# Kernel tuning notes

Measured on AMD Instinct MI355X. Metric: run time of the kernel, lower is better.

The kernel has to match this reference:

```python
import math, functools
import jax, jax.numpy as jnp
from jax import lax

D_MODEL = 1024
BATCH = 16
SEQ = 2048
DEPTH = 2
DEC_BATCH = 8
DEC_SEQ = 32
PAST_LEN = 2048

CHUNK = 64
LEFT_CHUNKS = 8
BAND_PAST = LEFT_CHUNKS * CHUNK
BAND = BAND_PAST + CHUNK
D_ATTN = D_MODEL // 2
HEAD_DIM = 64
N_HEADS = D_ATTN // HEAD_DIM
REL_CLIP = 128
N_REL = 2 * REL_CLIP + 1
D_POOL = D_MODEL // 2
POOL_WINDOWS = (2, 4, 8, 16)
N_POOL_GRP = len(POOL_WINDOWS)
POOL_GRP = D_POOL // N_POOL_GRP
POOL_PAD = max(POOL_WINDOWS) - 1
N_BRANCH = 2
IN_COLS = D_POOL + 3 * D_ATTN + N_BRANCH * D_MODEL
D_FF = 2816
CONV_W = 3
PLE_DIM = 256
EPS = 1e-6
NEG_INF = -1e30


def rmsnorm(x, g):
    xf = x.astype(jnp.float32)
    y = xf * lax.rsqrt(jnp.mean(xf * xf, axis=-1, keepdims=True) + EPS)
    return (y * g.astype(jnp.float32)).astype(x.dtype)


def pool_mixer(u, buf, pos0, w_grp, scale):
    B, L, _ = u.shape
    full = jnp.concatenate([buf, u], axis=1)
    ff = full.astype(jnp.float32)
    cs = jnp.concatenate([jnp.zeros_like(ff[:, :1]), jnp.cumsum(ff, axis=1)], axis=1)
    pos = pos0 + jnp.arange(L, dtype=jnp.int32)
    means = []
    for g, w in enumerate(POOL_WINDOWS):
        sl = slice(g * POOL_GRP, (g + 1) * POOL_GRP)
        end = cs[:, POOL_PAD + 1:POOL_PAD + 1 + L, sl]
        start = cs[:, POOL_PAD + 1 - w:POOL_PAD + 1 - w + L, sl]
        cnt = jnp.minimum(pos + 1, w).astype(jnp.float32)[None, :, None]
        means.append((end - start) / cnt)
    d = (jnp.concatenate(means, axis=-1) - u.astype(jnp.float32)).astype(u.dtype)
    d = d.reshape(B, L, N_POOL_GRP, POOL_GRP)
    y = jnp.einsum('blgc,gcd->blgd', d, w_grp).reshape(B, L, D_POOL) * scale
    return y, full[:, -POOL_PAD:]


def band_attend(q, k, v, q_pos, k_pos, k_valid, rel_bias):
    s = jnp.einsum('bqhd,bkhd->bhqk', q, k).astype(jnp.float32) * (HEAD_DIM ** -0.5)
    rel = jnp.clip(q_pos[:, None] - k_pos[None, :], -REL_CLIP, REL_CLIP) + REL_CLIP
    s = s + rel_bias[:, rel].astype(jnp.float32)[None]
    s = jnp.where(k_valid[None, None, None, :], s, NEG_INF)
    p = jax.nn.softmax(s, axis=-1)
    return jnp.einsum('bhqk,bkhd->bqhd', p.astype(v.dtype), v)


def chunk_attention_prompt(q, k, v, rel_bias):
    B, L, H, Dh = q.shape
    n_chunks = L // CHUNK
    pad = jnp.zeros((B, BAND_PAST, H, Dh), k.dtype)
    k_pad = jnp.concatenate([pad, k], axis=1)
    v_pad = jnp.concatenate([pad, v], axis=1)

    def one_chunk(c):
        start = c * CHUNK
        q_c = lax.dynamic_slice_in_dim(q, start, CHUNK, axis=1)
        k_b = lax.dynamic_slice_in_dim(k_pad, start, BAND, axis=1)
        v_b = lax.dynamic_slice_in_dim(v_pad, start, BAND, axis=1)
        q_pos = start + jnp.arange(CHUNK, dtype=jnp.int32)
        k_pos = start - BAND_PAST + jnp.arange(BAND, dtype=jnp.int32)
        return band_attend(q_c, k_b, v_b, q_pos, k_pos, k_pos >= 0, rel_bias)

    out = lax.map(one_chunk, jnp.arange(n_chunks, dtype=jnp.int32))
    out = jnp.moveaxis(out, 0, 1).reshape(B, L, H * Dh)
    keep = min(BAND_PAST, L)
    return out, k[:, L - keep:], v[:, L - keep:]


def chunk_attention_sample(q, k, v, cache_k, cache_v, rel_bias):
    B, L, H, Dh = q.shape
    n_c = cache_k.shape[1]
    k_all = jnp.concatenate([cache_k, k], axis=1)
    v_all = jnp.concatenate([cache_v, v], axis=1)
    q_pos = PAST_LEN + jnp.arange(L, dtype=jnp.int32)
    k_pos = jnp.concatenate([PAST_LEN - n_c + jnp.arange(n_c, dtype=jnp.int32), q_pos])
    out = band_attend(q, k_all, v_all, q_pos, k_pos, k_pos >= 0, rel_bias).reshape(B, L, H * Dh)
    return out, k, v


def conv_ffn(h, buf, w_up, w_dw, b_dw, w_down):
    L = h.shape[1]
    up = h @ w_up
    a, b = jnp.split(up, 2, axis=-1)
    full = jnp.concatenate([buf, a], axis=1)
    conv = b_dw + sum(full[:, t:t + L] * w_dw[t] for t in range(CONV_W))
    y = (jax.nn.gelu(conv) * b) @ w_down
    return y, full[:, -(CONV_W - 1):]


def trunk_layer(x, p_i, pool_buf, conv_buf, pos0, attn_fn, lw):
    (g_mix, w_in, b_gate, w_pool_grp, pool_scale, w_pool_proj, w_attn_proj, w_out,
     g_ffn, w_up, w_dw, b_dw, w_down, g_ple, w_ple, w_ple_gate) = lw
    B, L, _ = x.shape
    h = rmsnorm(x, g_mix)
    z = h @ w_in
    u, q, k, v, gl = jnp.split(
        z, [D_POOL, D_POOL + D_ATTN, D_POOL + 2 * D_ATTN, D_POOL + 3 * D_ATTN], axis=-1)
    g_pool, g_attn = jnp.split(jax.nn.sigmoid(gl + b_gate), 2, axis=-1)
    pool_out, new_pool = pool_mixer(u, pool_buf, pos0, w_pool_grp, pool_scale)
    attn_out, new_k, new_v = attn_fn(q.reshape(B, L, N_HEADS, HEAD_DIM),
                                     k.reshape(B, L, N_HEADS, HEAD_DIM),
                                     v.reshape(B, L, N_HEADS, HEAD_DIM))
    merged = g_pool * (pool_out @ w_pool_proj) + g_attn * (attn_out @ w_attn_proj)
    x = x + merged @ w_out
    ffn_out, new_conv = conv_ffn(rmsnorm(x, g_ffn), conv_buf, w_up, w_dw, b_dw, w_down)
    x = x + ffn_out
    x = x + (p_i @ w_ple) * jax.nn.sigmoid(rmsnorm(x, g_ple) @ w_ple_gate)
    return x, new_pool, new_k, new_v, new_conv


def setup_inputs(seed: int = 0) -> dict:
    key = jax.random.key(seed)
    ks = jax.random.split(key, 32)

    def nrm(k, shape, scale=1.0):
        return jax.random.normal(k, shape, jnp.float32) * scale

    n_cache_att = min(BAND_PAST, PAST_LEN)
    return {
        "x_prompt": nrm(ks[0], (BATCH, SEQ, D_MODEL)),
        "x_sample": nrm(ks[1], (DEC_BATCH, DEC_SEQ, D_MODEL)),
        "cache_pool": nrm(ks[2], (DEPTH, DEC_BATCH, POOL_PAD, D_POOL)),
        "cache_k": nrm(ks[3], (DEPTH, DEC_BATCH, n_cache_att, N_HEADS, HEAD_DIM)),
        "cache_v": nrm(ks[4], (DEPTH, DEC_BATCH, n_cache_att, N_HEADS, HEAD_DIM)),
        "cache_ffn_conv": nrm(ks[5], (DEPTH, DEC_BATCH, CONV_W - 1, D_FF)),
        "p_prompt": nrm(ks[6], (DEPTH, BATCH, SEQ, PLE_DIM)),
        "p_sample": nrm(ks[7], (DEPTH, DEC_BATCH, DEC_SEQ, PLE_DIM)),
        "g_mix": 1.0 + nrm(ks[8], (DEPTH, D_MODEL), 0.02),
        "w_in": nrm(ks[9], (DEPTH, D_MODEL, IN_COLS), D_MODEL ** -0.5),
        "b_gate": nrm(ks[10], (DEPTH, N_BRANCH * D_MODEL), 0.02),
        "w_pool_grp": nrm(ks[11], (DEPTH, N_POOL_GRP, POOL_GRP, POOL_GRP), POOL_GRP ** -0.5),
        "pool_scale": 1.0 + nrm(ks[12], (DEPTH, D_POOL), 0.02),
        "rel_bias": nrm(ks[13], (DEPTH, N_HEADS, N_REL), 0.5),
        "w_pool_proj": nrm(ks[14], (DEPTH, D_POOL, D_MODEL), D_POOL ** -0.5),
        "w_attn_proj": nrm(ks[15], (DEPTH, D_ATTN, D_MODEL), D_ATTN ** -0.5),
        "w_out": nrm(ks[16], (DEPTH, D_MODEL, D_MODEL), D_MODEL ** -0.5),
        "g_ffn": 1.0 + nrm(ks[17], (DEPTH, D_MODEL), 0.02),
        "w_up": nrm(ks[18], (DEPTH, D_MODEL, 2 * D_FF), D_MODEL ** -0.5),
        "w_dw": nrm(ks[19], (DEPTH, CONV_W, D_FF), CONV_W ** -0.5),
        "b_dw": nrm(ks[20], (DEPTH, D_FF), 0.02),
        "w_down": nrm(ks[21], (DEPTH, D_FF, D_MODEL), D_FF ** -0.5),
        "g_ple": 1.0 + nrm(ks[22], (DEPTH, D_MODEL), 0.02),
        "w_ple": nrm(ks[23], (DEPTH, PLE_DIM, D_MODEL), PLE_DIM ** -0.5),
        "w_ple_gate": nrm(ks[24], (DEPTH, D_MODEL, D_MODEL), D_MODEL ** -0.5),
        "g_final": 1.0 + nrm(ks[25], (D_MODEL,), 0.02),
    }


def reference(x_prompt, x_sample, cache_pool, cache_k, cache_v, cache_ffn_conv, p_prompt, p_sample,
              g_mix, w_in, b_gate, w_pool_grp, pool_scale, rel_bias, w_pool_proj, w_attn_proj, w_out,
              g_ffn, w_up, w_dw, b_dw, w_down, g_ple, w_ple, w_ple_gate, g_final):
    xp, xs = x_prompt, x_sample
    B = xp.shape[0]
    pool_p, k_p, v_p, conv_p = [], [], [], []
    pool_s, k_s, v_s, conv_s = [], [], [], []
    for i in range(DEPTH):
        lw = (g_mix[i], w_in[i], b_gate[i], w_pool_grp[i], pool_scale[i], w_pool_proj[i],
              w_attn_proj[i], w_out[i], g_ffn[i], w_up[i], w_dw[i], b_dw[i], w_down[i],
              g_ple[i], w_ple[i], w_ple_gate[i])
        xp, a1, a2, a3, a4 = trunk_layer(
            xp, p_prompt[i],
            jnp.zeros((B, POOL_PAD, D_POOL), xp.dtype),
            jnp.zeros((B, CONV_W - 1, D_FF), xp.dtype),
            0,
            functools.partial(chunk_attention_prompt, rel_bias=rel_bias[i]),
            lw)
        pool_p.append(a1); k_p.append(a2); v_p.append(a3); conv_p.append(a4)
        xs, b1, b2, b3, b4 = trunk_layer(
            xs, p_sample[i], cache_pool[i], cache_ffn_conv[i], PAST_LEN,
            functools.partial(chunk_attention_sample, cache_k=cache_k[i], cache_v=cache_v[i],
                              rel_bias=rel_bias[i]),
            lw)
        pool_s.append(b1); k_s.append(b2); v_s.append(b3); conv_s.append(b4)
    y_prompt = rmsnorm(xp, g_final)
    y_sample = rmsnorm(xs, g_final)
    new_pool_prompt = jnp.stack(pool_p)
    new_k_prompt = jnp.stack(k_p)
    new_v_prompt = jnp.stack(v_p)
    new_conv_prompt = jnp.stack(conv_p)
    new_pool_sample = jnp.stack(pool_s)
    new_k_sample = jnp.stack(k_s)
    new_v_sample = jnp.stack(v_s)
    new_conv_sample = jnp.stack(conv_s)
    return (y_prompt, y_sample, new_pool_prompt, new_k_prompt, new_v_prompt, new_conv_prompt,
            new_pool_sample, new_k_sample, new_v_sample, new_conv_sample)
```

## Files before the change

kernel.hip:

```cpp
#include <hip/hip_runtime.h>
#include <hip/hip_cooperative_groups.h>
#include <cstdio>
#include <cstdint>
namespace cg = cooperative_groups;
namespace pg8 {
#define PG8_LAS __attribute__((address_space(3)))
typedef unsigned short bf16_t;
typedef short bf16x8 __attribute__((ext_vector_type(8)));
typedef float f32x4 __attribute__((ext_vector_type(4)));
typedef unsigned u32x4 __attribute__((ext_vector_type(4)));
constexpr int BM = 256, BK = 64, HALF = 128, HTB = HALF * BK * 2  , STAGE_BYTES = 8 * HTB, NXCD = 8, WGM = 8;

__host__ __device__ __forceinline__ int lds_byte(int r, int c) { const int st = (r >> 4) * 2 + (c >> 5), rr = r & 15, cc = c & 31, ob = rr * 64 + cc * 2; return st * 1024 + (ob ^ (((ob >> 9) & 1) << 5)); }
__host__ __device__ __forceinline__ void stage_rc(int b, int& R, int& C) { const int st = b / 1024, sb = b % 1024, swz = sb ^ (((sb >> 9) & 1) << 5); R = (st >> 1) * 16 + swz / 64; C = (st & 1) * 32 + (swz % 64) / 2; }
__host__ __device__ __forceinline__ int perm32(int rho) { const int n = rho >> 4, i = rho & 15; return 8 * (i >> 2) + 4 * n + (i & 3); }

struct Unit { int pm, pn; };
struct Gemm { const bf16_t* A; const bf16_t* Bt; int M, N, K; };

struct StaticOrder {
    int nM, nN, nwg, G, c;
    __host__ __device__ void init(int M, int N, int G_, int c_) { nM = M / BM; nN = N / BM; nwg = nM * nN; G = G_; c = c_; }
    __host__ __device__ bool next(int i, Unit& u) const {
        const long L = (long)i * G + c; if (L >= nwg) return false;
// ... 16 lines not shown
constexpr size_t MiB = 1u << 20;
constexpr size_t WL_IN = 0, WL_C = 8 * MiB, WL_AP = 9 * MiB, WL_OUT = 10 * MiB, WL_UP = 12 * MiB, WL_DOWN = 23 * MiB, WL_PLE = 29 * MiB  , WL_PG = 30 * MiB, WL_SIZE = 32 * MiB;
static_assert(WL_DOWN + (size_t)1024 * 2816 * 2 <= WL_PLE && WL_UP + (size_t)5632 * 1024 * 2 <= WL_DOWN, "weights map");
constexpr size_t WS_W = 1 * MiB;
constexpr size_t WS_HB = WS_W + 2 * WL_SIZE;
constexpr size_t WS_R = WS_HB + 65 * MiB;
constexpr size_t R_U = 0, R_Q = 33 * MiB, R_K = 66 * MiB, R_VT = 99 * MiB, R_G = 131 * MiB, R_D = 260 * MiB, R_KS = 293 * MiB, R_VTS = 298 * MiB;
constexpr size_t R_A = 0, R_ACT = 178 * MiB;
constexpr size_t R_PB = 0, R_T = 17 * MiB, R_HB3 = 82 * MiB;
constexpr size_t R_STG = 303 * MiB, R_STG2 = 357 * MiB;
constexpr size_t R_MG = 303 * MiB;
constexpr size_t WS_END = WS_R + 368 * MiB;
static_assert((size_t)MT * 2816 * 2 <= 178 * MiB && (size_t)MT * 2048 * 2 <= 129 * MiB && (size_t)MT * 512 * 2 <= 33 * MiB && (size_t)MT * 1024 * 2 <= 65 * MiB, "ws map");
static_assert(WS_END <= 512 * MiB, "ws budget");

constexpr size_t S_POOLP = 0, S_KP = 16 * 15 * 512, S_VP = S_KP + (size_t)16 * 512 * 512, S_POOLS = S_VP + (size_t)16 * 512 * 512, S_KS = S_POOLS + 8 * 15 * 512, S_VS = S_KS + 8 * 32 * 512, S_END = S_VS + 8 * 32 * 512;
constexpr size_t S_CONVP = 0, S_CONVS = 16 * 2 * 2816, S_CEND = S_CONVS + 8 * 2 * 2816;
typedef float f32x2 __attribute__((ext_vector_type(2)));
__device__ __forceinline__ unsigned cvt_pk_bf16(float lo, float hi) { unsigned r; asm volatile("v_cvt_pk_bf16_f32 %0, %1, %2" : "=v"(r) : "v"(lo), "v"(hi)); return r; }
__device__ __forceinline__ float bflo(unsigned u) { return __uint_as_float(u << 16); }
__device__ __forceinline__ float bfhi(unsigned u) { return __uint_as_float(u & 0xffff0000u); }
__device__ __forceinline__ float sigmoidf_(float x) { return __builtin_amdgcn_rcpf(1.0f + __builtin_amdgcn_exp2f(-1.4426950408889634f * x)); }
__device__ __forceinline__ float gelu_tanh(float x) { const float u = 1.5957691216057308f * x * (1.0f + 0.044715f * x * x); return x * sigmoidf_(u); }
__device__ __forceinline__ u32x4 pack8(const f32x4 a, const f32x4 b) { u32x4 w; w.x = cvt_pk_bf16(a[0], a[1]); w.y = cvt_pk_bf16(a[2], a[3]); w.z = cvt_pk_bf16(b[0], b[1]); w.w = cvt_pk_bf16(b[2], b[3]); return w; }
__device__ __forceinline__ void unpack8(const u32x4 w, f32x4& a, f32x4& b) { a = (f32x4){bflo(w.x), bfhi(w.x), bflo(w.y), bfhi(w.y)}; b = (f32x4){bflo(w.z), bfhi(w.z), bflo(w.w), bfhi(w.w)}; }

#define EPI_LOOP_BEGIN asm volatile("" : "+v"(fr), "+v"(fq));     \
    _Pragma("unroll") for (int ai = 0; ai < 2; ++ai) _Pragma("unroll") for (int m = 0; m < 4; ++m) { const int row = u.pm * BM + ai * HALF + wr * 64 + m * 16 + fr; \
    _Pragma("unroll") for (int bj = 0; bj < 2; ++bj) { const int c = u.pn * BM + bj * HALF + wc * 32 + 8 * fq; f32x4 v0 = acc[ai][bj][m][0], v1 = acc[ai][bj][m][1];
#define EPI_LOOP_END } asm volatile("" ::: "memory"); }

struct EpiG1 {
    static constexpr bool PERM = true, AFTER_DRAIN = false;
    unsigned char* wsb; const float* bgate; int layer;
    __device__ __forceinline__ void operator()(const f32x4 (&acc)[2][2][4][2], const Unit& u, int wr, int wc, int fr, int fq) const {
        const int kind = u.pn < 8 ? (u.pn >> 1) : 4; const bool samp = u.pm >= MP / BM;
        unsigned char* wsb = this->wsb; asm volatile("" : "+s"(wsb));
        bf16_t* const U = (bf16_t*)(wsb + WS_R + R_U); bf16_t* const Q = (bf16_t*)(wsb + WS_R + R_Q); bf16_t* const Kp = (bf16_t*)(wsb + WS_R + R_K); bf16_t* const Vtp = (bf16_t*)(wsb + WS_R + R_VT);
        bf16_t* const Ks = (bf16_t*)(wsb + WS_R + R_KS); bf16_t* const Vts = (bf16_t*)(wsb + WS_R + R_VTS); bf16_t* const G = (bf16_t*)(wsb + WS_R + R_G); float* const out = (float*)(wsb + WS_R + R_STG);
        EPI_LOOP_BEGIN
            int b, t; if (samp) { const int rs = row - MP; b = rs >> 5; t = rs & 31; } else { b = row >> 11; t = row & 2047; }
            if (kind == 0) {
                *(u32x4*)(U + (size_t)row * 512 + c) = pack8(v0, v1);
                if (!samp) { if (t >= SEQ - 15) { float* o = out + S_POOLP + ((size_t)b * 15 + (t - (SEQ - 15))) * 512 + c; *(f32x4*)o = v0; *(f32x4*)(o + 4) = v1; } }
                else { if (t >= DSEQ - 15) { float* o = out + S_POOLS + ((size_t)b * 15 + (t - (DSEQ - 15))) * 512 + c; *(f32x4*)o = v0; *(f32x4*)(o + 4) = v1; } }
            } else if (kind == 1) {
                *(u32x4*)(Q + (size_t)row * 512 + (c - 512)) = pack8(v0 * 0.125f, v1 * 0.125f);
            } else if (kind == 2) {
                const int ck = c - 1024;
                if (!samp) { *(u32x4*)(Kp + (size_t)row * 512 + ck) = pack8(v0, v1);
                    if (t >= SEQ - 512) { float* o = out + S_KP + ((size_t)b * 512 + (t - (SEQ - 512))) * 512 + ck; *(f32x4*)o = v0; *(f32x4*)(o + 4) = v1; } }
                else { *(u32x4*)(Ks + ((size_t)b * KS_ROWS + KCACHE + t) * 512 + ck) = pack8(v0, v1);
                    float* o = out + S_KS + ((size_t)b * 32 + t) * 512 + ck; *(f32x4*)o = v0; *(f32x4*)(o + 4) = v1; }
            } else if (kind == 3) {
                const int cv = c - 1536, h = cv >> 6, d0 = cv & 63; const u32x4 w = pack8(v0, v1);
                bf16_t* vb; size_t pitch;
                if (!samp) { vb = Vtp + ((size_t)(b * 8 + h) * 64 + d0) * SEQ + t; pitch = SEQ;
                    if (t >= SEQ - 512) { float* o = out + S_VP + ((size_t)b * 512 + (t - (SEQ - 512))) * 512 + cv; *(f32x4*)o = v0; *(f32x4*)(o + 4) = v1; } }
                else { vb = Vts + ((size_t)(b * 8 + h) * 64 + d0) * KS_ROWS + KCACHE + t; pitch = KS_ROWS;
                    float* o = out + S_VS + ((size_t)b * 32 + t) * 512 + cv; *(f32x4*)o = v0; *(f32x4*)(o + 4) = v1; }
                vb[0 * pitch] = (bf16_t)(w.x & 0xffffu); vb[1 * pitch] = (bf16_t)(w.x >> 16); vb[2 * pitch] = (bf16_t)(w.y & 0xffffu); vb[3 * pitch] = (bf16_t)(w.y >> 16);
                vb[4 * pitch] = (bf16_t)(w.z & 0xffffu); vb[5 * pitch] = (bf16_t)(w.z >> 16); vb[6 * pitch] = (bf16_t)(w.w & 0xffffu); vb[7 * pitch] = (bf16_t)(w.w >> 16);
            } else {
                const int cgt = c - 2048; const f32x4 b0 = *(const f32x4*)(bgate + cgt), b1 = *(const f32x4*)(bgate + cgt + 4);
                v0 = v0 + b0; v1 = v1 + b1;
                _Pragma("unroll") for (int j = 0; j < 4; ++j) { v0[j] = sigmoidf_(v0[j]); v1[j] = sigmoidf_(v1[j]); }
                *(u32x4*)(G + (size_t)row * 2048 + cgt) = pack8(v0, v1);
            }
        EPI_LOOP_END
    }
};
template <int MODE> struct EpiGate {
    static constexpr bool PERM = true, AFTER_DRAIN = false;
    bf16_t* O; int ldc; const bf16_t* G; int goff;
    __device__ __forceinline__ void operator()(const f32x4 (&acc)[2][2][4][2], const Unit& u, int wr, int wc, int fr, int fq) const {
        EPI_LOOP_BEGIN
            bf16_t* op = O + (size_t)row * ldc + c;
            if (MODE >= 1) { f32x4 g0, g1; unpack8(*(const u32x4*)(G + (size_t)row * 2048 + goff + c), g0, g1); v0 = v0 * g0; v1 = v1 * g1; }
            if (MODE == 2) { f32x4 p0, p1; unpack8(*(const u32x4*)op, p0, p1); v0 = v0 + p0; v1 = v1 + p1; }
            *(u32x4*)op = pack8(v0, v1);
        EPI_LOOP_END
    }
};
struct EpiRes {
    static constexpr bool PERM = true, AFTER_DRAIN = false;
    const float* bp; const float* bs; float* X;
    __device__ __forceinline__ void operator()(const f32x4 (&acc)[2][2][4][2], const Unit& u, int wr, int wc, int fr, int fq) const {
        const float* base = u.pm >= MP / BM ? bs - (size_t)MP * DM : bp;
        asm volatile("" : "+v"(fr), "+v"(fq));
        const size_t off0 = (size_t)(u.pm * BM + wr * 64 + fr) * DM + u.pn * BM + wc * 32 + 8 * fq;
        f32x4 cur[2][2], nxt[2][2];
#pragma unroll
        for (int bj = 0; bj < 2; ++bj) { cur[bj][0] = *(const f32x4*)(base + off0 + bj * HALF); cur[bj][1] = *(const f32x4*)(base + off0 + bj * HALF + 4); }
#pragma unroll
        for (int it = 0; it < 8; ++it) { const int ai = it >> 2, m = it & 3; const size_t off = off0 + (size_t)(ai * HALF + m * 16) * DM;
            if (it < 7) { const size_t offn = off0 + (size_t)(((it + 1) >> 2) * HALF + ((it + 1) & 3) * 16) * DM;
#pragma unroll
                for (int bj = 0; bj < 2; ++bj) { nxt[bj][0] = *(const f32x4*)(base + offn + bj * HALF); nxt[bj][1] = *(const f32x4*)(base + offn + bj * HALF + 4); } }
#pragma unroll
            for (int bj = 0; bj < 2; ++bj) { *(f32x4*)(X + off + bj * HALF) = cur[bj][0] + acc[ai][bj][m][0]; *(f32x4*)(X + off + bj * HALF + 4) = cur[bj][1] + acc[ai][bj][m][1]; }
#pragma unroll
            for (int bj = 0; bj < 2; ++bj) { cur[bj][0] = nxt[bj][0]; cur[bj][1] = nxt[bj][1]; }
            asm volatile("" ::: "memory"); }
    }
};
struct EpiPle {
    static constexpr bool PERM = true, AFTER_DRAIN = false;
    const bf16_t* T; float* X;
    __device__ __forceinline__ void operator()(const f32x4 (&acc)[2][2][4][2], const Unit& u, int wr, int wc, int fr, int fq) const {
        EPI_LOOP_BEGIN
            const size_t off = (size_t)row * DM + c; f32x4 t0, t1; unpack8(*(const u32x4*)(T + off), t0, t1);
            f32x4 x0 = *(const f32x4*)(X + off), x1 = *(const f32x4*)(X + off + 4);
            _Pragma("unroll") for (int j = 0; j < 4; ++j) { x0[j] += t0[j] * sigmoidf_(v0[j]); x1[j] += t1[j] * sigmoidf_(v1[j]); }
            *(f32x4*)(X + off) = x0; *(f32x4*)(X + off + 4) = x1;
        EPI_LOOP_END
    }
};
struct EpiUpA {
    static constexpr bool PERM = true, AFTER_DRAIN = false;
    bf16_t* A; float* out; int layer;
    __device__ __forceinline__ void operator()(const f32x4 (&acc)[2][2][4][2], const Unit& u, int wr, int wc, int fr, int fq) const {
        const bool samp = u.pm >= MP / BM;
        EPI_LOOP_BEGIN
            *(u32x4*)(A + (size_t)row * DFF + c) = pack8(v0, v1);
            if (!samp) { const int b = row >> 11, t = row & 2047; if (t >= SEQ - 2) { float* o = out + S_CONVP + ((size_t)b * 2 + (t - (SEQ - 2))) * DFF + c; *(f32x4*)o = v0; *(f32x4*)(o + 4) = v1; } }
            else { const int rs = row - MP, b = rs >> 5, t = rs & 31; if (t >= DSEQ - 2) { float* o = out + S_CONVS + ((size_t)b * 2 + (t - (DSEQ - 2))) * DFF + c; *(f32x4*)o = v0; *(f32x4*)(o + 4) = v1; } }
        EPI_LOOP_END
    }
};
struct EpiUpB {
    static constexpr bool PERM = true, AFTER_DRAIN = false;
    const bf16_t* A; bf16_t* ACT; const float* wdw; const float* bdw; const float* cconv;
    __device__ __forceinline__ void operator()(const f32x4 (&acc)[2][2][4][2], const Unit& u, int wr, int wc, int fr, int fq) const {
        const bool samp = u.pm >= MP / BM;
        EPI_LOOP_BEGIN
            int b, t; if (samp) { const int rs = row - MP; b = rs >> 5; t = rs & 31; } else { b = row >> 11; t = row & 2047; }
            const bf16_t* ap = A + (size_t)row * DFF + c;
            f32x4 a00, a01, a10, a11, a20, a21;
            unpack8(*(const u32x4*)ap, a00, a01);
            if (t >= 1) unpack8(*(const u32x4*)(ap - DFF), a10, a11);
            else if (samp) { const float* cp = cconv + ((size_t)b * 2 + 1) * DFF + c; a10 = *(const f32x4*)cp; a11 = *(const f32x4*)(cp + 4); }
            else { a10 = (f32x4){0.f, 0.f, 0.f, 0.f}; a11 = a10; }
            if (t >= 2) unpack8(*(const u32x4*)(ap - 2 * DFF), a20, a21);
            else if (samp) { const float* cp = cconv + ((size_t)b * 2 + t) * DFF + c; a20 = *(const f32x4*)cp; a21 = *(const f32x4*)(cp + 4); }
            else { a20 = (f32x4){0.f, 0.f, 0.f, 0.f}; a21 = a20; }
            const f32x4 w00 = *(const f32x4*)(wdw + c), w01 = *(const f32x4*)(wdw + c + 4), w10 = *(const f32x4*)(wdw + DFF + c), w11 = *(const f32x4*)(wdw + DFF + c + 4),
                        w20 = *(const f32x4*)(wdw + 2 * DFF + c), w21 = *(const f32x4*)(wdw + 2 * DFF + c + 4), bb0 = *(const f32x4*)(bdw + c), bb1 = *(const f32x4*)(bdw + c + 4);
            f32x4 s0 = bb0 + w00 * a20 + w10 * a10 + w20 * a00, s1 = bb1 + w01 * a21 + w11 * a11 + w21 * a01;
            _Pragma("unroll") for (int j = 0; j < 4; ++j) { s0[j] = gelu_tanh(s0[j]) * v0[j]; s1[j] = gelu_tanh(s1[j]) * v1[j]; }
            *(u32x4*)(ACT + (size_t)row * DFF + c) = pack8(s0, s1);
        EPI_LOOP_END
    }
};

template <class Epi, class Sched, bool ALIGN_EPI = false, bool SP2 = false>
__device__ __forceinline__ void gemm_phase(PG8_LAS unsigned char* lds, const Gemm g, const Sched& S, const Epi& E) {
    int tid_ = threadIdx.x; asm volatile("" : "+v"(tid_));
    const int tid = tid_, wid = __builtin_amdgcn_readfirstlane(tid >> 6), lane = tid & 63, wr = wid >> 2, wc = wid & 3, fr = lane & 15, fq = lane >> 4;
    int K_ = g.K; if (g.K < 512) asm volatile("" : "+s"(K_));
// ... 415 lines not shown
        bf16_t* op = O + (size_t)row * 1024 + col;
        if (MODE >= 1) v *= bflo(G[(size_t)row * 2048 + goff + col]);
        if (MODE == 2) v += bflo(*op);
        *op = (bf16_t)(cvt_pk_bf16(v, 0.f) & 0xffffu);
    }
};
struct SRes { const float* base; float* Xo; __device__ __forceinline__ void operator()(int row, int col, float v) const { const size_t o = (size_t)row * DM + col; Xo[o] = base[o] + v; } };
struct SPle { const bf16_t* T; float* Xo; __device__ __forceinline__ void operator()(int row, int col, float v) const { const size_t o = (size_t)row * DM + col; Xo[o] += bflo(T[o]) * sigmoidf_(v); } };
template <class F>
__device__ __forceinline__ void small_gemm(LAS unsigned char* lds, const bf16_t* A, const bf16_t* Bt, int K, const F& f) {
    int tid_ = threadIdx.x; asm volatile("" : "+v"(tid_));
    const int tid = tid_, lane = tid & 63, wave = __builtin_amdgcn_readfirstlane(tid >> 6), r = lane & 31, hi = lane >> 5, kw = K >> 3;
    LAS float* red = (LAS float*)lds;
    for (int tile = blockIdx.x; tile < 256; tile += gridDim.x) {
        const int half = (tile >> 3) & 1, q = (tile & 7) + 8 * (tile >> 4), r0 = MP + (q >> 4) * 32, c0 = (2 * (q & 15) + half) * 32;
        const bf16_t* ap = A + (size_t)(r0 + r) * K + wave * kw + 8 * hi; const bf16_t* bp = Bt + (size_t)(c0 + r) * K + wave * kw + 8 * hi;
        f32x16 acc;
#pragma unroll
        for (int i = 0; i < 16; ++i) acc[i] = 0.f;
#pragma unroll 2
        for (int k = 0; k < kw; k += 16) acc = __builtin_amdgcn_mfma_f32_32x32x16_bf16(*(const bf16x8*)(ap + k), *(const bf16x8*)(bp + k), acc, 0, 0, 0);
#pragma unroll
        for (int i = 0; i < 16; ++i) red[(wave * 16 + i) * 64 + lane] = acc[i];
        __syncthreads();
#pragma unroll
        for (int h = 0; h < 2; ++h) { const int e = tid + 512 * h, i = e >> 6, ln = e & 63; float v = 0.f;
#pragma unroll
            for (int w = 0; w < 8; ++w) v += red[w * 1024 + e];
            f(r0 + (i & 3) + 8 * (i >> 2) + 4 * (ln >> 5), c0 + (ln & 31), v); }
        __syncthreads();
    }
}

__device__ __forceinline__ void convert_weights(LAS unsigned char* lds, int l, int vw, int nvw, int wave, int lane, int it_lo = 0, int it_hi = 1 << 30, bool do_fold = true) {
    LAS float* scr = (LAS float*)(lds + wave * 16384);
    constexpr int I_IN = 16 * 128, I_AP = 8 * 32, I_OUT = 16 * 32, I_UP = 16 * 176, I_DOWN = 44 * 32, I_PLE = 4 * 32, I_PG = 16 * 32;
    constexpr int I_LAYER = I_IN + I_AP + I_OUT + I_UP + I_DOWN + I_PLE + I_PG;
    unsigned char* wl = (unsigned char*)ARG(27) + WS_W + (size_t)l * WL_SIZE;
    const int nfold = (do_fold && nvw > 1024) ? 256 : 0;
    const int it_end = it_hi < I_LAYER ? it_hi : I_LAYER;
    if (vw >= nfold) for (int it = it_lo + vw - nfold; it < it_end; it += nvw - nfold) { int rr = it;
        if (rr < I_IN) { transpose_item(w_in + (size_t)l * 1024 * 4096, 1024, 4096, (bf16_t*)(wl + WL_IN), scr, rr, lane); continue; } rr -= I_IN;
        if (rr < I_AP) { transpose_item(w_attn_proj + (size_t)l * 512 * 1024, 512, 1024, (bf16_t*)(wl + WL_AP), scr, rr, lane); continue; } rr -= I_AP;
        if (rr < I_OUT) { transpose_item(w_out + (size_t)l * 1024 * 1024, 1024, 1024, (bf16_t*)(wl + WL_OUT), scr, rr, lane); continue; } rr -= I_OUT;
        if (rr < I_UP) { transpose_item(w_up + (size_t)l * 1024 * 5632, 1024, 5632, (bf16_t*)(wl + WL_UP), scr, rr, lane); continue; } rr -= I_UP;
        if (rr < I_DOWN) { transpose_item(w_down + (size_t)l * 2816 * 1024, 2816, 1024, (bf16_t*)(wl + WL_DOWN), scr, rr, lane); continue; } rr -= I_DOWN;
        if (rr < I_PLE) { transpose_item(w_ple + (size_t)l * 256 * 1024, 256, 1024, (bf16_t*)(wl + WL_PLE), scr, rr, lane); continue; } rr -= I_PLE;
        transpose_item(w_ple_gate + (size_t)l * 1024 * 1024, 1024, 1024, (bf16_t*)(wl + WL_PG), scr, rr, lane);
    }
    if (do_fold && (vw < nfold || nfold == 0)) for (int it = vw; it < 256; it += (nfold ? nfold : nvw))
        fold_item(w_pool_grp + (size_t)l * 4 * 128 * 128, pool_scale + l * 512, w_pool_proj + (size_t)l * 512 * 1024, (bf16_t*)(wl + WL_C), it, lane);
}

template <int L, int STEP>
__device__ __forceinline__ void layer_body(LAS unsigned char* lds) {
    constexpr int l = L;
    const int G = gridDim.x, ngw = G * NWAVES, ngt = G * NTHREADS;
#define ws ((unsigned char*)ARG(27))
#define out ((float*)ARG(26))
#define X out

#define WLP(off) ((const bf16_t*)(ws + WS_W + (size_t)l * WL_SIZE + (off)))
#define Win_t WLP(WL_IN)
#define Wc_t WLP(WL_C)
#define Wap_t WLP(WL_AP)
#define Wout_t WLP(WL_OUT)
#define Wup_t WLP(WL_UP)
#define Wdown_t WLP(WL_DOWN)
#define Wple_t WLP(WL_PLE)
#define Wpg_t WLP(WL_PG)
        if (RUNP(1))
        {
        FRESH_IDS();
        norm_rows_bf16(l == 0 ? x_prompt : X, l == 0 ? x_sample : X + (size_t)MP * DM, g_mix + l * DM, HB, gw, ngw, lane);
            const float* ck = cache_k + (size_t)l * DBATCH * KCACHE * 512; const float* cv = cache_v + (size_t)l * DBATCH * KCACHE * 512;
            for (int i = gtid; i < DBATCH * KCACHE * 64; i += ngt) { const int b = i >> 15, rem = i & 32767, rw = rem >> 6, c8 = (rem & 63) * 8;
                const float* s = ck + ((size_t)b * KCACHE + rw) * 512 + c8; const f32x4 a = *(const f32x4*)s, bq = *(const f32x4*)(s + 4);
                *(u32x4*)(Ksb + ((size_t)b * KS_ROWS + rw) * 512 + c8) = pack8(a, bq); }
            for (int it = gw; it < DBATCH * 8 * 64; it += ngw) { const int b = it >> 9, h = (it >> 6) & 7, p0 = (it & 63) * 8;
                float v[8];
#pragma unroll
                for (int j = 0; j < 8; ++j) v[j] = cv[((size_t)b * KCACHE + p0 + j) * 512 + h * 64 + lane];
                u32x4 o; o.x = pk2(v[0], v[1]); o.y = pk2(v[2], v[3]); o.z = pk2(v[4], v[5]); o.w = pk2(v[6], v[7]);
                *(u32x4*)(Vtsb + ((size_t)(b * 8 + h) * 64 + lane) * KS_ROWS + p0) = o; }
        }
        GRID_SYNC();
        if (RUNP(2))
        { Gemm g{HB, Win_t, MT, 4096, 1024}; StaticOrder S; S.init(MT, 4096, G, (int)blockIdx.x);
          EpiG1 E{ws, b_gate + l * 2048, l};
          gemm_phase<EpiG1, StaticOrder, true, true>(lds, g, S, E);
          if (l == 0 && STEP < 0) {
              constexpr int nwg = (MT / 256) * 16; int busy = nwg - ((nwg - 1) / G) * G; if (busy >= G) busy = 0;
              if ((int)blockIdx.x >= busy) { FRESH_IDS(); const int vw_ = ((int)blockIdx.x - busy) * NWAVES + wave, nvw_ = (G - busy) * NWAVES;
                  convert_weights(lds, 0, vw_, nvw_, wave, lane, 16 * 128 + 8 * 32 + 16 * 32, 1 << 30, false);
                  convert_weights(lds, 1, vw_, nvw_, wave, lane); } } }
        GRID_SYNC();
        if (RUNP(3))
        {
            FRESH_IDS();
            {
                const float* stg = (const float*)RP(R_STG);
                const size_t so[6] = {S_POOLP, S_KP, S_VP, S_POOLS, S_KS, S_VS}, oo[6] = {O_POOLP, O_KP, O_VP, O_POOLS, O_KS, O_VS}, nn[6] = {S_KP - S_POOLP, S_VP - S_KP, S_POOLS - S_VP, S_KS - S_POOLS, S_VS - S_KS, S_END - S_VS};
#pragma unroll
                for (int k = 0; k < 6; ++k) for (size_t i = (size_t)gtid * 4; i < nn[k]; i += (size_t)ngt * 4) *(f32x4*)(out + oo[k] + (size_t)l * nn[k] + i) = *(const f32x4*)(stg + so[k] + i);
            }
            const float* cp = cache_pool + (size_t)l * DBATCH * 15 * 512;
            for (int i = gtid; i < MT * 64; i += ngt) { const int row = i >> 6, c8 = (i & 63) * 8, w = 2 << (c8 >> 7);
                f32x4 s0 = {0.f, 0.f, 0.f, 0.f}, s1 = s0, u0, u1; float cnt;
                unpack8(*(const u32x4*)(Ub + (size_t)row * 512 + c8), u0, u1);
                if (row < MP) { const int t = row & 2047, n = (t + 1) < w ? (t + 1) : w; cnt = (float)n;
                    s0 = u0; s1 = u1;
#define POOL_TAPS(W) _Pragma("unroll") for (int j = 1; j < (W); ++j) { const bool ok = j <= t; f32x4 a, b; unpack8(*(const u32x4*)(Ub + (size_t)(ok ? row - j : row) * 512 + c8), a, b); const float mk = ok ? 1.f : 0.f; s0 += a * mk; s1 += b * mk; }
                    if (w == 2) { POOL_TAPS(2) } else if (w == 4) { POOL_TAPS(4) } else if (w == 8) { POOL_TAPS(8) } else { POOL_TAPS(16) } }
                else { const int rs = row - MP, b = rs >> 5, t = rs & 31; cnt = (float)w;
                    for (int j = 0; j < w; ++j) { const int tt = t - j; f32x4 a, bq;
                        if (tt >= 0) unpack8(*(const u32x4*)(Ub + (size_t)(row - j) * 512 + c8), a, bq);
                        else { const float* s = cp + ((size_t)b * 15 + 15 + tt) * 512 + c8; a = *(const f32x4*)s; bq = *(const f32x4*)(s + 4); }
                        s0 += a; s1 += bq; } }
                const float ic = 1.0f / cnt;
                *(u32x4*)(Db + (size_t)row * 512 + c8) = pack8(s0 * ic - u0, s1 * ic - u1); }
            LAS float* tball = (LAS float*)lds;
            for (int i = tid; i < 8 * 257; i += NTHREADS) tball[i] = rel_bias[(size_t)l * 8 * 257 + i] * LOG2E;
            __syncthreads();
            for (int ui = gw; ui < 4096 + 64; ui += ngw) {
                const int h = ui & 7; const LAS float* tb = tball + h * 257;
                if (ui < 4096) { const int bc = ui >> 3, b = bc >> 5, c = bc & 31; const long row0 = (long)b * SEQ + c * 64, krow0 = (long)b * SEQ + (long)(c - 8) * 64;
                    attn_unit<2>(Qb + row0 * 512 + h * 64, Kb + krow0 * 512 + h * 64, Vtb + ((long)(b * 8 + h) * 64) * SEQ + (long)(c - 8) * 64, SEQ, c < 8 ? (8 - c) * 2 : 0, 18, 512, tb, Qb + row0 * 512 + h * 64, lane); }
                else { const int b = (ui - 4096) >> 3; const long row0 = (long)MP + b * DSEQ;
                    attn_unit<1>(Qb + row0 * 512 + h * 64, Ksb + (long)b * KS_ROWS * 512 + h * 64, Vtsb + ((long)(b * 8 + h) * 64) * KS_ROWS, KS_ROWS, 0, 17, 512, tb, Qb + row0 * 512 + h * 64, lane); }
            }
        }
        GRID_SYNC();
        if (RUNP(4))
        { StaticOrder S; S.init(MP, 1024, G, (int)blockIdx.x);
          { Gemm g{Db, Wc_t, MP, 1024, 512}; EpiGate<1> E{MG, 1024, Gb, 0}; gemm_phase<EpiGate<1>, StaticOrder, true, true>(lds, g, S, E); }
          { Gemm g{Qb, Wap_t, MP, 1024, 512}; EpiGate<2> E{MG, 1024, Gb, 1024}; gemm_phase<EpiGate<2>, StaticOrder, true, true>(lds, g, S, E); }
          small_gemm(lds, Db, Wc_t, 512, SGate<1>{MG, Gb, 0}); small_gemm(lds, Qb, Wap_t, 512, SGate<2>{MG, Gb, 1024}); }
        GRID_SYNC();
        if (RUNP(5))
        { Gemm g{MG, Wout_t, MP, 1024, 1024}; StaticOrder S; S.init(MP, 1024, G, (int)blockIdx.x);
          EpiRes E{l == 0 ? x_prompt : X, l == 0 ? x_sample : X + (size_t)MP * DM, X}; gemm_phase<EpiRes, StaticOrder, true, true>(lds, g, S, E);
          small_gemm(lds, MG, Wout_t, 1024, SRes{l == 0 ? x_sample - (size_t)MP * DM : X, X}); }
        GRID_SYNC();
        if (RUNP(6))
        { FRESH_IDS(); norm_rows_bf16(X, X + (size_t)MP * DM, g_ffn + l * DM, HB, gw, ngw, lane); }
        GRID_SYNC();
        if (RUNP(7))
        { Gemm g{HB, Wup_t, MT, 2816, 1024}; StaticOrder S; S.init(MT, 2816, G, (int)blockIdx.x);
          EpiUpA E{Aup, (float*)RP(R_STG2), l}; gemm_phase<EpiUpA, StaticOrder, true, true>(lds, g, S, E); }
        GRID_SYNC();
        if (RUNP(8))
        { Gemm g{HB, Wup_t + (size_t)2816 * 1024, MT, 2816, 1024}; StaticOrder S; S.init(MT, 2816, G, (int)blockIdx.x);
          EpiUpB E{Aup, ACT, w_dw + (size_t)l * 3 * DFF, b_dw + (size_t)l * DFF, cache_conv + (size_t)l * DBATCH * 2 * DFF}; gemm_phase<EpiUpB, StaticOrder, true, true>(lds, g, S, E); }
        GRID_SYNC();
        if (RUNP(9))
        { Gemm g{ACT, Wdown_t, MP, 1024, 2816}; StaticOrder S; S.init(MP, 1024, G, (int)blockIdx.x);
          EpiRes E{X, X + (size_t)MP * DM, X}; gemm_phase<EpiRes, StaticOrder, true, true>(lds, g, S, E);
          small_gemm(lds, ACT, Wdown_t, 2816, SRes{X, X}); }
        GRID_SYNC();
        if (RUNP(10))
        { FRESH_IDS(); norm_rows_bf16(X, X + (size_t)MP * DM, g_ple + l * DM, HB3, gw, ngw, lane);
          { const float* stg = (const float*)RP(R_STG2);
            for (size_t i = (size_t)gtid * 4; i < S_CONVS; i += (size_t)ngt * 4) *(f32x4*)(out + O_CONVP + (size_t)l * S_CONVS + i) = *(const f32x4*)(stg + S_CONVP + i);
            for (size_t i = (size_t)gtid * 4; i < S_CEND - S_CONVS; i += (size_t)ngt * 4) *(f32x4*)(out + O_CONVS + (size_t)l * (S_CEND - S_CONVS) + i) = *(const f32x4*)(stg + S_CONVS + i); }
          const float* pp = p_prompt + (size_t)l * MP * 256; const float* ps = p_sample + (size_t)l * MS * 256;
          for (int i = gtid; i < MT * 32; i += ngt) { const size_t e = (size_t)i * 8; const float* s = e < (size_t)MP * 256 ? pp + e : ps + (e - (size_t)MP * 256);
              const f32x4 a = *(const f32x4*)s, b = *(const f32x4*)(s + 4); *(u32x4*)(Pb + e) = pack8(a, b); } }
        GRID_SYNC();
        if (RUNP(11))
        { StaticOrder S; S.init(MP, 1024, G, (int)blockIdx.x);
          { Gemm g{Pb, Wple_t, MP, 1024, 256}; EpiGate<0> E{Tb, 1024, nullptr, 0}; gemm_phase<EpiGate<0>, StaticOrder, true, true>(lds, g, S, E); }
          { Gemm g{HB3, Wpg_t, MP, 1024, 1024}; EpiPle E{Tb, X}; gemm_phase<EpiPle, StaticOrder, true, true>(lds, g, S, E); }
          small_gemm(lds, Pb, Wple_t, 256, SGate<0>{Tb, nullptr, 0}); small_gemm(lds, HB3, Wpg_t, 1024, SPle{Tb, X}); }
        GRID_SYNC();

}

template <int STEP>
__global__ void __launch_bounds__(NTHREADS, 2) mega_fwd(Args args) {
    extern __shared__ __attribute__((aligned(16))) unsigned char lds_raw[];
    LAS unsigned char* lds = (LAS unsigned char*)lds_raw;
    cg::grid_group grid = cg::this_grid();
    const int G = gridDim.x, ngw = G * NWAVES, ngt = G * NTHREADS;
    for (int u = threadIdx.x; u < 64; u += NTHREADS) ((LAS unsigned*)(lds + 131072))[u] = 0u;
    __syncthreads();
    if (threadIdx.x == 0) { LAS unsigned long long* tab = (LAS unsigned long long*)(lds + ARGTAB_OFF);
        tab[0] = (unsigned long long)args.in[0];
        tab[1] = (unsigned long long)args.in[1];
        tab[2] = (unsigned long long)args.in[2];
        tab[3] = (unsigned long long)args.in[3];
        tab[4] = (unsigned long long)args.in[4];
        tab[5] = (unsigned long long)args.in[5];
        tab[6] = (unsigned long long)args.in[6];
        tab[7] = (unsigned long long)args.in[7];
        tab[8] = (unsigned long long)args.in[8];
        tab[9] = (unsigned long long)args.in[9];
        tab[10] = (unsigned long long)args.in[10];
        tab[11] = (unsigned long long)args.in[11];
        tab[12] = (unsigned long long)args.in[12];
        tab[13] = (unsigned long long)args.in[13];
        tab[14] = (unsigned long long)args.in[14];
        tab[15] = (unsigned long long)args.in[15];
        tab[16] = (unsigned long long)args.in[16];
        tab[17] = (unsigned long long)args.in[17];
        tab[18] = (unsigned long long)args.in[18];
        tab[19] = (unsigned long long)args.in[19];
        tab[20] = (unsigned long long)args.in[20];
        tab[21] = (unsigned long long)args.in[21];
        tab[22] = (unsigned long long)args.in[22];
        tab[23] = (unsigned long long)args.in[23];
        tab[24] = (unsigned long long)args.in[24];
        tab[25] = (unsigned long long)args.in[25];
        tab[26] = (unsigned long long)args.p_out; tab[27] = (unsigned long long)args.p_ws; }
    __syncthreads();
    if (STEP < 0) { (void)xcd_barrier_post((unsigned*)ARG(27), (volatile LAS unsigned*)(lds + 131072)); grid.sync(); }
    if (STEP < 0 || STEP == 0) {
        FRESH_IDS();
        constexpr int I_EARLY = 16 * 128 + 8 * 32 + 16 * 32;
        convert_weights(lds, 0, gw, ngw, wave, lane, 0, STEP < 0 ? I_EARLY : (1 << 30));
        if (STEP >= 0) convert_weights(lds, 1, gw, ngw, wave, lane);
    }

    layer_body<0, STEP>(lds);
    layer_body<1, STEP>(lds);
    if (STEP < 0 || STEP == 22)
    { FRESH_IDS(); norm_rows_f32(X, g_final, gw, ngw, lane); }
}

#undef ws
#undef out
#undef X
extern "C" void kernel_launch(void* const* d_in, const int* in_sizes, int n_in, void* d_out, int out_size, void* d_ws, size_t ws_size, hipStream_t stream) {
    static int grid = 0;
    if (grid == 0) {
        if (n_in != 26 || (size_t)out_size != O_END || ws_size < WS_END) { fprintf(stderr, "kernel_launch: unexpected shapes: n_in %d out %d ws %zu (need %zu)\n", n_in, out_size, ws_size, (size_t)WS_END); grid = -1; return; }
        int dev = 0, cus = 0, per_cu = 0;
        hipGetDevice(&dev); hipDeviceGetAttribute(&cus, hipDeviceAttributeMultiprocessorCount, dev);
        if (hipFuncSetAttribute((const void*)mega_fwd<-1>, hipFuncAttributeMaxDynamicSharedMemorySize, LDS_BYTES) != hipSuccess) { fprintf(stderr, "kernel_launch: hipFuncSetAttribute failed\n"); grid = -1; return; }
        if (hipOccupancyMaxActiveBlocksPerMultiprocessor(&per_cu, (const void*)mega_fwd<-1>, NTHREADS, LDS_BYTES) != hipSuccess || per_cu < 1) { fprintf(stderr, "kernel_launch: occupancy query gives %d\n", per_cu); grid = -1; (void)hipGetLastError(); return; }
        grid = cus;
#if !ONE_LAUNCH
        { typedef void (*kfn)(Args);
          const kfn fa[23] = {mega_fwd<0>, mega_fwd<1>, mega_fwd<2>, mega_fwd<3>, mega_fwd<4>, mega_fwd<5>, mega_fwd<6>, mega_fwd<7>, mega_fwd<8>, mega_fwd<9>, mega_fwd<10>, mega_fwd<11>,
                              mega_fwd<12>, mega_fwd<13>, mega_fwd<14>, mega_fwd<15>, mega_fwd<16>, mega_fwd<17>, mega_fwd<18>, mega_fwd<19>, mega_fwd<20>, mega_fwd<21>, mega_fwd<22>};
          for (int i = 0; i < 23; ++i) if (hipFuncSetAttribute((const void*)fa[i], hipFuncAttributeMaxDynamicSharedMemorySize, LDS_BYTES) != hipSuccess) { fprintf(stderr, "kernel_launch: hipFuncSetAttribute failed for step %d\n", i); grid = -1; return; } }
#endif
    }
    if (grid < 0) return;
    if (hipMemsetAsync(d_ws, 0, 65536, stream) != hipSuccess) { fprintf(stderr, "memset failed\n"); return; }
    Args a{};
    for (int i = 0; i < 26; ++i) a.in[i] = (const float*)d_in[i];
    a.p_out = (float*)d_out; a.p_ws = (unsigned char*)d_ws;
// ... 12 lines not shown
```

Before: 3.699 ms.

## Write cache outputs directly from epilogues and convert layer-0 weights fully upfront

```diff
diff --git a/kernel.hip b/kernel.hip
--- a/kernel.hip
+++ b/kernel.hip
@@ -72,33 +72,33 @@
 
 struct EpiG1 {
     static constexpr bool PERM = true, AFTER_DRAIN = false;
-    unsigned char* wsb; const float* bgate; int layer;
+    unsigned char* wsb; const float* bgate; int layer; float* dout;
     __device__ __forceinline__ void operator()(const f32x4 (&acc)[2][2][4][2], const Unit& u, int wr, int wc, int fr, int fq) const {
         const int kind = u.pn < 8 ? (u.pn >> 1) : 4; const bool samp = u.pm >= MP / BM;
         unsigned char* wsb = this->wsb; asm volatile("" : "+s"(wsb));
         bf16_t* const U = (bf16_t*)(wsb + WS_R + R_U); bf16_t* const Q = (bf16_t*)(wsb + WS_R + R_Q); bf16_t* const Kp = (bf16_t*)(wsb + WS_R + R_K); bf16_t* const Vtp = (bf16_t*)(wsb + WS_R + R_VT);
-        bf16_t* const Ks = (bf16_t*)(wsb + WS_R + R_KS); bf16_t* const Vts = (bf16_t*)(wsb + WS_R + R_VTS); bf16_t* const G = (bf16_t*)(wsb + WS_R + R_G); float* const out = (float*)(wsb + WS_R + R_STG);
+        bf16_t* const Ks = (bf16_t*)(wsb + WS_R + R_KS); bf16_t* const Vts = (bf16_t*)(wsb + WS_R + R_VTS); bf16_t* const G = (bf16_t*)(wsb + WS_R + R_G);
         EPI_LOOP_BEGIN
             int b, t; if (samp) { const int rs = row - MP; b = rs >> 5; t = rs & 31; } else { b = row >> 11; t = row & 2047; }
             if (kind == 0) {
                 *(u32x4*)(U + (size_t)row * 512 + c) = pack8(v0, v1);
-                if (!samp) { if (t >= SEQ - 15) { float* o = out + S_POOLP + ((size_t)b * 15 + (t - (SEQ - 15))) * 512 + c; *(f32x4*)o = v0; *(f32x4*)(o + 4) = v1; } }
-                else { if (t >= DSEQ - 15) { float* o = out + S_POOLS + ((size_t)b * 15 + (t - (DSEQ - 15))) * 512 + c; *(f32x4*)o = v0; *(f32x4*)(o + 4) = v1; } }
+                if (!samp) { if (t >= SEQ - 15) { float* o = dout + O_POOLP + (size_t)layer * (16 * 15 * 512) + ((size_t)b * 15 + (t - (SEQ - 15))) * 512 + c; *(f32x4*)o = v0; *(f32x4*)(o + 4) = v1; } }
+                else { if (t >= DSEQ - 15) { float* o = dout + O_POOLS + (size_t)layer * (8 * 15 * 512) + ((size_t)b * 15 + (t - (DSEQ - 15))) * 512 + c; *(f32x4*)o = v0; *(f32x4*)(o + 4) = v1; } }
             } else if (kind == 1) {
                 *(u32x4*)(Q + (size_t)row * 512 + (c - 512)) = pack8(v0 * 0.125f, v1 * 0.125f);
             } else if (kind == 2) {
                 const int ck = c - 1024;
                 if (!samp) { *(u32x4*)(Kp + (size_t)row * 512 + ck) = pack8(v0, v1);
-                    if (t >= SEQ - 512) { float* o = out + S_KP + ((size_t)b * 512 + (t - (SEQ - 512))) * 512 + ck; *(f32x4*)o = v0; *(f32x4*)(o + 4) = v1; } }
+                    if (t >= SEQ - 512) { float* o = dout + O_KP + (size_t)layer * (16 * 512 * 512) + ((size_t)b * 512 + (t - (SEQ - 512))) * 512 + ck; *(f32x4*)o = v0; *(f32x4*)(o + 4) = v1; } }
                 else { *(u32x4*)(Ks + ((size_t)b * KS_ROWS + KCACHE + t) * 512 + ck) = pack8(v0, v1);
-                    float* o = out + S_KS + ((size_t)b * 32 + t) * 512 + ck; *(f32x4*)o = v0; *(f32x4*)(o + 4) = v1; }
+                    float* o = dout + O_KS + (size_t)layer * (8 * 32 * 512) + ((size_t)b * 32 + t) * 512 + ck; *(f32x4*)o = v0; *(f32x4*)(o + 4) = v1; }
             } else if (kind == 3) {
                 const int cv = c - 1536, h = cv >> 6, d0 = cv & 63; const u32x4 w = pack8(v0, v1);
                 bf16_t* vb; size_t pitch;
                 if (!samp) { vb = Vtp + ((size_t)(b * 8 + h) * 64 + d0) * SEQ + t; pitch = SEQ;
-                    if (t >= SEQ - 512) { float* o = out + S_VP + ((size_t)b * 512 + (t - (SEQ - 512))) * 512 + cv; *(f32x4*)o = v0; *(f32x4*)(o + 4) = v1; } }
+                    if (t >= SEQ - 512) { float* o = dout + O_VP + (size_t)layer * (16 * 512 * 512) + ((size_t)b * 512 + (t - (SEQ - 512))) * 512 + cv; *(f32x4*)o = v0; *(f32x4*)(o + 4) = v1; } }
                 else { vb = Vts + ((size_t)(b * 8 + h) * 64 + d0) * KS_ROWS + KCACHE + t; pitch = KS_ROWS;
-                    float* o = out + S_VS + ((size_t)b * 32 + t) * 512 + cv; *(f32x4*)o = v0; *(f32x4*)(o + 4) = v1; }
+                    float* o = dout + O_VS + (size_t)layer * (8 * 32 * 512) + ((size_t)b * 32 + t) * 512 + cv; *(f32x4*)o = v0; *(f32x4*)(o + 4) = v1; }
                 vb[0 * pitch] = (bf16_t)(w.x & 0xffffu); vb[1 * pitch] = (bf16_t)(w.x >> 16); vb[2 * pitch] = (bf16_t)(w.y & 0xffffu); vb[3 * pitch] = (bf16_t)(w.y >> 16);
                 vb[4 * pitch] = (bf16_t)(w.z & 0xffffu); vb[5 * pitch] = (bf16_t)(w.z >> 16); vb[6 * pitch] = (bf16_t)(w.w & 0xffffu); vb[7 * pitch] = (bf16_t)(w.w >> 16);
             } else {
@@ -163,8 +163,8 @@
         const bool samp = u.pm >= MP / BM;
         EPI_LOOP_BEGIN
             *(u32x4*)(A + (size_t)row * DFF + c) = pack8(v0, v1);
-            if (!samp) { const int b = row >> 11, t = row & 2047; if (t >= SEQ - 2) { float* o = out + S_CONVP + ((size_t)b * 2 + (t - (SEQ - 2))) * DFF + c; *(f32x4*)o = v0; *(f32x4*)(o + 4) = v1; } }
-            else { const int rs = row - MP, b = rs >> 5, t = rs & 31; if (t >= DSEQ - 2) { float* o = out + S_CONVS + ((size_t)b * 2 + (t - (DSEQ - 2))) * DFF + c; *(f32x4*)o = v0; *(f32x4*)(o + 4) = v1; } }
+            if (!samp) { const int b = row >> 11, t = row & 2047; if (t >= SEQ - 2) { float* o = out + O_CONVP + (size_t)layer * (16 * 2 * 2816) + ((size_t)b * 2 + (t - (SEQ - 2))) * DFF + c; *(f32x4*)o = v0; *(f32x4*)(o + 4) = v1; } }
+            else { const int rs = row - MP, b = rs >> 5, t = rs & 31; if (t >= DSEQ - 2) { float* o = out + O_CONVS + (size_t)layer * (8 * 2 * 2816) + ((size_t)b * 2 + (t - (DSEQ - 2))) * DFF + c; *(f32x4*)o = v0; *(f32x4*)(o + 4) = v1; } }
         EPI_LOOP_END
     }
 };
@@ -646,14 +646,13 @@
     }
 }
 
-__device__ __forceinline__ void convert_weights(LAS unsigned char* lds, int l, int vw, int nvw, int wave, int lane, int it_lo = 0, int it_hi = 1 << 30, bool do_fold = true) {
+__device__ __forceinline__ void convert_weights(LAS unsigned char* lds, int l, int vw, int nvw, int wave, int lane) {
     LAS float* scr = (LAS float*)(lds + wave * 16384);
     constexpr int I_IN = 16 * 128, I_AP = 8 * 32, I_OUT = 16 * 32, I_UP = 16 * 176, I_DOWN = 44 * 32, I_PLE = 4 * 32, I_PG = 16 * 32;
     constexpr int I_LAYER = I_IN + I_AP + I_OUT + I_UP + I_DOWN + I_PLE + I_PG;
     unsigned char* wl = (unsigned char*)ARG(27) + WS_W + (size_t)l * WL_SIZE;
-    const int nfold = (do_fold && nvw > 1024) ? 256 : 0;
-    const int it_end = it_hi < I_LAYER ? it_hi : I_LAYER;
-    if (vw >= nfold) for (int it = it_lo + vw - nfold; it < it_end; it += nvw - nfold) { int rr = it;
+    const int nfold = nvw > 1024 ? 256 : 0;
+    if (vw >= nfold) for (int it = vw - nfold; it < I_LAYER; it += nvw - nfold) { int rr = it;
         if (rr < I_IN) { transpose_item(w_in + (size_t)l * 1024 * 4096, 1024, 4096, (bf16_t*)(wl + WL_IN), scr, rr, lane); continue; } rr -= I_IN;
         if (rr < I_AP) { transpose_item(w_attn_proj + (size_t)l * 512 * 1024, 512, 1024, (bf16_t*)(wl + WL_AP), scr, rr, lane); continue; } rr -= I_AP;
         if (rr < I_OUT) { transpose_item(w_out + (size_t)l * 1024 * 1024, 1024, 1024, (bf16_t*)(wl + WL_OUT), scr, rr, lane); continue; } rr -= I_OUT;
@@ -662,7 +661,7 @@
         if (rr < I_PLE) { transpose_item(w_ple + (size_t)l * 256 * 1024, 256, 1024, (bf16_t*)(wl + WL_PLE), scr, rr, lane); continue; } rr -= I_PLE;
         transpose_item(w_ple_gate + (size_t)l * 1024 * 1024, 1024, 1024, (bf16_t*)(wl + WL_PG), scr, rr, lane);
     }
-    if (do_fold && (vw < nfold || nfold == 0)) for (int it = vw; it < 256; it += (nfold ? nfold : nvw))
+    if (vw < nfold || nfold == 0) for (int it = vw; it < 256; it += (nfold ? nfold : nvw))
         fold_item(w_pool_grp + (size_t)l * 4 * 128 * 128, pool_scale + l * 512, w_pool_proj + (size_t)l * 512 * 1024, (bf16_t*)(wl + WL_C), it, lane);
 }
 
@@ -701,23 +700,15 @@
         GRID_SYNC();
         if (RUNP(2))
         { Gemm g{HB, Win_t, MT, 4096, 1024}; StaticOrder S; S.init(MT, 4096, G, (int)blockIdx.x);
-          EpiG1 E{ws, b_gate + l * 2048, l};
+          EpiG1 E{ws, b_gate + l * 2048, l, out};
           gemm_phase<EpiG1, StaticOrder, true, true>(lds, g, S, E);
           if (l == 0 && STEP < 0) {
               constexpr int nwg = (MT / 256) * 16; int busy = nwg - ((nwg - 1) / G) * G; if (busy >= G) busy = 0;
-              if ((int)blockIdx.x >= busy) { FRESH_IDS(); const int vw_ = ((int)blockIdx.x - busy) * NWAVES + wave, nvw_ = (G - busy) * NWAVES;
-                  convert_weights(lds, 0, vw_, nvw_, wave, lane, 16 * 128 + 8 * 32 + 16 * 32, 1 << 30, false);
-                  convert_weights(lds, 1, vw_, nvw_, wave, lane); } } }
+              if ((int)blockIdx.x >= busy) { FRESH_IDS(); convert_weights(lds, 1, ((int)blockIdx.x - busy) * NWAVES + wave, (G - busy) * NWAVES, wave, lane); } } }
         GRID_SYNC();
         if (RUNP(3))
         {
             FRESH_IDS();
-            {
-                const float* stg = (const float*)RP(R_STG);
-                const size_t so[6] = {S_POOLP, S_KP, S_VP, S_POOLS, S_KS, S_VS}, oo[6] = {O_POOLP, O_KP, O_VP, O_POOLS, O_KS, O_VS}, nn[6] = {S_KP - S_POOLP, S_VP - S_KP, S_POOLS - S_VP, S_KS - S_POOLS, S_VS - S_KS, S_END - S_VS};
-#pragma unroll
-                for (int k = 0; k < 6; ++k) for (size_t i = (size_t)gtid * 4; i < nn[k]; i += (size_t)ngt * 4) *(f32x4*)(out + oo[k] + (size_t)l * nn[k] + i) = *(const f32x4*)(stg + so[k] + i);
-            }
             const float* cp = cache_pool + (size_t)l * DBATCH * 15 * 512;
             for (int i = gtid; i < MT * 64; i += ngt) { const int row = i >> 6, c8 = (i & 63) * 8, w = 2 << (c8 >> 7);
                 f32x4 s0 = {0.f, 0.f, 0.f, 0.f}, s1 = s0, u0, u1; float cnt;
@@ -761,7 +752,7 @@
         GRID_SYNC();
         if (RUNP(7))
         { Gemm g{HB, Wup_t, MT, 2816, 1024}; StaticOrder S; S.init(MT, 2816, G, (int)blockIdx.x);
-          EpiUpA E{Aup, (float*)RP(R_STG2), l}; gemm_phase<EpiUpA, StaticOrder, true, true>(lds, g, S, E); }
+          EpiUpA E{Aup, out, l}; gemm_phase<EpiUpA, StaticOrder, true, true>(lds, g, S, E); }
         GRID_SYNC();
         if (RUNP(8))
         { Gemm g{HB, Wup_t + (size_t)2816 * 1024, MT, 2816, 1024}; StaticOrder S; S.init(MT, 2816, G, (int)blockIdx.x);
@@ -774,9 +765,6 @@
         GRID_SYNC();
         if (RUNP(10))
         { FRESH_IDS(); norm_rows_bf16(X, X + (size_t)MP * DM, g_ple + l * DM, HB3, gw, ngw, lane);
-          { const float* stg = (const float*)RP(R_STG2);
-            for (size_t i = (size_t)gtid * 4; i < S_CONVS; i += (size_t)ngt * 4) *(f32x4*)(out + O_CONVP + (size_t)l * S_CONVS + i) = *(const f32x4*)(stg + S_CONVP + i);
-            for (size_t i = (size_t)gtid * 4; i < S_CEND - S_CONVS; i += (size_t)ngt * 4) *(f32x4*)(out + O_CONVS + (size_t)l * (S_CEND - S_CONVS) + i) = *(const f32x4*)(stg + S_CONVS + i); }
           const float* pp = p_prompt + (size_t)l * MP * 256; const float* ps = p_sample + (size_t)l * MS * 256;
           for (int i = gtid; i < MT * 32; i += ngt) { const size_t e = (size_t)i * 8; const float* s = e < (size_t)MP * 256 ? pp + e : ps + (e - (size_t)MP * 256);
               const f32x4 a = *(const f32x4*)s, b = *(const f32x4*)(s + 4); *(u32x4*)(Pb + e) = pack8(a, b); } }
@@ -830,8 +818,7 @@
     if (STEP < 0) { (void)xcd_barrier_post((unsigned*)ARG(27), (volatile LAS unsigned*)(lds + 131072)); grid.sync(); }
     if (STEP < 0 || STEP == 0) {
         FRESH_IDS();
-        constexpr int I_EARLY = 16 * 128 + 8 * 32 + 16 * 32;
-        convert_weights(lds, 0, gw, ngw, wave, lane, 0, STEP < 0 ? I_EARLY : (1 << 30));
+        convert_weights(lds, 0, gw, ngw, wave, lane);
         if (STEP >= 0) convert_weights(lds, 1, gw, ngw, wave, lane);
     }
 
```

New measurement: 3.667 ms. About the same (-0.9%).
